# Kernel tuning notes

Measured on AMD Instinct MI355X. Metric: run time of the kernel, lower is better.

## Reference

```python
import math
import jax
import jax.numpy as jnp
from jax import lax


D_MODEL = 1024
BATCH = 8
SEQ = 4096
DEPTH = 2

GRID_W = 64
CTX_LEN = 256
N_BRANCH = 3
MIX_W = 512
SHORT_CONV = 4
DN_H = 4
DN_DK = 128
DN_DV = MIX_W // DN_H
DN_W = DN_H * DN_DK
DN_CHUNK = 64
LRU_W = MIX_W
LRU_G = 8
LRU_BS = LRU_W // LRU_G
LRU_C = 8.0
DA_H = 4
DA_D = 64
DA_DV = MIX_W // DA_H
DA_QW = DA_H * 2 * DA_D
ATTN_BLOCK = 128
ROPE_BASE = 10000.0
ROPE_NF = DA_D // 4
D_FF = -(-8 * D_MODEL // (3 * 256)) * 256
SPLIT = (DN_W, DN_W, DN_H * DN_DV, DN_H * DN_DV, 2 * DN_H, 2 * DN_H, LRU_W, LRU_W, DA_QW, DA_QW, DA_H * DA_DV, N_BRANCH * D_MODEL)
IN_COLS = sum(SPLIT)


def rmsnorm(x, w, eps=1e-6):
    xf = x.astype(jnp.float32)
    y = xf * lax.rsqrt(jnp.mean(xf * xf, axis=-1, keepdims=True) + eps) * w.astype(jnp.float32)
    return y.astype(x.dtype)


def l2norm(x, eps=1e-6):
    xf = x.astype(jnp.float32)
    return xf * lax.rsqrt(jnp.sum(xf * xf, axis=-1, keepdims=True) + eps)


def modulate(h, shift, scale):
    return h * (1.0 + scale[:, None]) + shift[:, None]


def split_cols(p):
    out, start = [], 0
    for size in SPLIT:
        out.append(p[..., start:start + size])
        start += size
    return out


def flip_t(t):
    return jnp.flip(t, axis=1)


def ident_t(t):
    return t


def centred_dwconv(x, w):
    K = w.shape[0]
    left = (K - 1) // 2
    T = x.shape[1]
    xp = jnp.pad(x, ((0, 0), (left, K - 1 - left), (0, 0)))
    y = xp[:, 0:T] * w[0]
    for j in range(1, K):
        y = y + xp[:, j:j + T] * w[j]
    return y


def axial_angles(n_tokens):
    rows = n_tokens // GRID_W
    row = jnp.repeat(jnp.arange(rows, dtype=jnp.float32), GRID_W)
    col = jnp.tile(jnp.arange(GRID_W, dtype=jnp.float32), rows)
    inv = ROPE_BASE ** (-jnp.arange(ROPE_NF, dtype=jnp.float32) / ROPE_NF)
    return jnp.stack([row[:, None] * inv, col[:, None] * inv], axis=1)


def rope_2d(x, rope_cs):
    cos, sin = rope_cs
    B, T, H, Dh = x.shape
    xr = x.astype(jnp.float32).reshape(B, T, H, 2, 2, Dh // 4)
    x1, x2 = xr[..., 0, :], xr[..., 1, :]
    cos = cos[None, :, None]
    sin = sin[None, :, None]
    out = jnp.stack([x1 * cos - x2 * sin, x2 * cos + x1 * sin], axis=-2)
    return out.reshape(B, T, H, Dh).astype(x.dtype)


def gated_delta_chunked(q, k, v, g, beta, s0):
    B, T, H, DK = q.shape
    DV = v.shape[-1]
    C = DN_CHUNK
    N = T // C

    def to_chunks(t):
        t = t.astype(jnp.float32).reshape((B, N, C, H) + t.shape[3:])
        return jnp.moveaxis(t, (1, 3), (0, 2))

    q = to_chunks(q) * (DK ** -0.5)
    k = to_chunks(k)
    v = to_chunks(v)
    beta = to_chunks(beta)
    g = jnp.cumsum(to_chunks(g), axis=-1)
    incl = jnp.tril(jnp.ones((C, C), dtype=bool))
    strict = jnp.tril(jnp.ones((C, C), dtype=bool), -1)
    diff = g[..., :, None] - g[..., None, :]
    decay = jnp.where(incl, jnp.exp(jnp.where(incl, diff, 0.0)), 0.0)
    kb = k * beta[..., None]
    lower = jnp.where(strict, jnp.einsum('nbhid,nbhjd->nbhij', kb, k) * decay, 0.0)
    a_mat = lower + jnp.eye(C, dtype=jnp.float32)
    w = lax.linalg.triangular_solve(a_mat, kb * jnp.exp(g)[..., None], left_side=True, lower=True, unit_diagonal=True)
    u = lax.linalg.triangular_solve(a_mat, v * beta[..., None], left_side=True, lower=True, unit_diagonal=True)
    qk = jnp.where(incl, jnp.einsum('nbhid,nbhjd->nbhij', q, k) * decay, 0.0)
    q_in = q * jnp.exp(g)[..., None]
    k_out = k * jnp.exp(g[..., -1:] - g)[..., None]
    g_end = jnp.exp(g[..., -1])

    def step(s, inp):
        q_n, w_n, u_n, qk_n, ko_n, ge_n = inp
        v_new = u_n - jnp.einsum('bhck,bhkv->bhcv', w_n, s)
        o = jnp.einsum('bhck,bhkv->bhcv', q_n, s) + jnp.einsum('bhij,bhjv->bhiv', qk_n, v_new)
        s = s * ge_n[..., None, None] + jnp.einsum('bhck,bhcv->bhkv', ko_n, v_new)
        return s, o

    s_fin, o = lax.scan(step, s0.astype(jnp.float32), (q_in, w, u, qk, k_out, g_end))
    o = jnp.moveaxis(o, (0, 2), (1, 3)).reshape(B, T, H, DV)
    return o, s_fin


def deltanet_branch(pc, pl, conv_w, a_log, dt_bias, out_norm, need_ctx):
    def prep(q, k, v, a, b):
        B, T, _ = q.shape
        qkv = jax.nn.silu(centred_dwconv(jnp.concatenate([q, k, v], axis=-1), conv_w))
        q, k, v = jnp.split(qkv, [DN_W, 2 * DN_W], axis=-1)
        q = l2norm(q.reshape(B, T, DN_H, DN_DK))
        k = l2norm(k.reshape(B, T, DN_H, DN_DK))
        v = v.reshape(B, T, DN_H, DN_DV)
        g = -jnp.exp(a_log.astype(jnp.float32)) * jax.nn.softplus(a.reshape(B, T, 2, DN_H).astype(jnp.float32) + dt_bias.astype(jnp.float32))
        bt = jax.nn.sigmoid(b.reshape(B, T, 2, DN_H).astype(jnp.float32))
        return q, k, v, g, bt

    qc, kc, vc, gc, bc = prep(pc[0], pc[1], pc[2], pc[4], pc[5])
    ql, kl, vl, gl, bl = prep(pl[0], pl[1], pl[2], pl[4], pl[5])
    B = ql.shape[0]
    outs_c, outs_l = [], []
    for d in range(2):
        f = flip_t if d else ident_t
        s0 = jnp.zeros((B, DN_H, DN_DK, DN_DV), jnp.float32)
        oc, s_ctx = gated_delta_chunked(f(qc), f(kc), f(vc), f(gc[:, :, d]), f(bc[:, :, d]), s0)
        ol, _ = gated_delta_chunked(f(ql), f(kl), f(vl), f(gl[:, :, d]), f(bl[:, :, d]), s_ctx)
        outs_c.append(f(oc))
        outs_l.append(f(ol))

    def finish(o, z):
        B, T = z.shape[:2]
        o = rmsnorm(o, out_norm) * jax.nn.silu(z.reshape(B, T, DN_H, DN_DV).astype(jnp.float32))
        return o.reshape(B, T, DN_H * DN_DV).astype(z.dtype)

    y_l = finish(outs_l[0] + outs_l[1], pl[3])
    y_c = finish(outs_c[0] + outs_c[1], pc[3]) if need_ctx else None
    return y_c, y_l


def rglru_coeffs(xb, wa, ba, wi, bi, lam):
    B, T, W = xb.shape
    xg = xb.reshape(B, T, LRU_G, LRU_BS)
    r = jax.nn.sigmoid((jnp.einsum('btgi,gij->btgj', xg, wa).reshape(B, T, W) + ba).astype(jnp.float32))
    i = jax.nn.sigmoid((jnp.einsum('btgi,gij->btgj', xg, wi).reshape(B, T, W) + bi).astype(jnp.float32))
    log_a = -LRU_C * r * jax.nn.softplus(-lam.astype(jnp.float32))
    a = jnp.exp(log_a)
    b = jnp.sqrt(1.0 - jnp.exp(2.0 * log_a)) * (i * xb.astype(jnp.float32))
    return a, b


def linear_scan(a, b, h0):
    def combine(e1, e2):
        a1, b1 = e1
        a2, b2 = e2
        return a1 * a2, a2 * b1 + b2
    a_cum, b_cum = lax.associative_scan(combine, (a, b), axis=1)
    return b_cum + a_cum * h0[:, None, :]


def rglru_branch(pc, pl, conv_w, conv_b, wa, ba, wi, bi, lam, need_ctx):
    xc = centred_dwconv(pc[0], conv_w) + conv_b
    xl = centred_dwconv(pl[0], conv_w) + conv_b
    B = xl.shape[0]
    hs_c, hs_l = [], []
    for d in range(2):
        f = flip_t if d else ident_t
        a, b = rglru_coeffs(f(xc), wa[d], ba[d], wi[d], bi[d], lam[d])
        h_c = linear_scan(a, b, jnp.zeros((B, LRU_W), jnp.float32))
        a, b = rglru_coeffs(f(xl), wa[d], ba[d], wi[d], bi[d], lam[d])
        h_l = linear_scan(a, b, h_c[:, -1])
        hs_c.append(f(h_c))
        hs_l.append(f(h_l))

    def finish(h, y):
        return (h * jax.nn.gelu(y.astype(jnp.float32))).astype(y.dtype)

    y_l = finish(hs_l[0] + hs_l[1], pl[1])
    y_c = finish(hs_c[0] + hs_c[1], pc[1]) if need_ctx else None
    return y_c, y_l


def diff_attend(q1, q2, k1, k2, v, lam):
    scale = DA_D ** -0.5
    s1 = jnp.einsum('bqhd,bkhd->bhqk', q1.astype(jnp.float32), k1) * scale
    s2 = jnp.einsum('bqhd,bkhd->bhqk', q2.astype(jnp.float32), k2) * scale
    p = jax.nn.softmax(s1, axis=-1) - lam * jax.nn.softmax(s2, axis=-1)
    return jnp.einsum('bhqk,bkhv->bqhv', p, v)


def diffattn_branch(pc, pl, rope_cs, lam_vecs, sub_norm, lam_init, need_ctx):
    def heads(q, k, v):
        B, T, _ = q.shape
        q = q.reshape(B, T, DA_H, 2, DA_D)
        k = k.reshape(B, T, DA_H, 2, DA_D)
        return q[..., 0, :], q[..., 1, :], k[..., 0, :], k[..., 1, :], v.reshape(B, T, DA_H, DA_DV)

    q1c, q2c, k1c, k2c, vc = heads(pc[0], pc[1], pc[2])
    q1l, q2l, k1l, k2l, vl = heads(pl[0], pl[1], pl[2])
    q1l = rope_2d(q1l, rope_cs)
    q2l = rope_2d(q2l, rope_cs)
    k1l = rope_2d(k1l, rope_cs)
    k2l = rope_2d(k2l, rope_cs)
    lv = lam_vecs.astype(jnp.float32)
    lam = jnp.exp(jnp.sum(lv[0] * lv[1])) - jnp.exp(jnp.sum(lv[2] * lv[3])) + lam_init
    k1c32, k2c32, vc32 = k1c.astype(jnp.float32), k2c.astype(jnp.float32), vc.astype(jnp.float32)
    k1 = jnp.concatenate([k1c32, k1l.astype(jnp.float32)], axis=1)
    k2 = jnp.concatenate([k2c32, k2l.astype(jnp.float32)], axis=1)
    v = jnp.concatenate([vc32, vl.astype(jnp.float32)], axis=1)
    B, T = q1l.shape[:2]
    nb = T // ATTN_BLOCK

    def blocks(t):
        return jnp.moveaxis(t.reshape(B, nb, ATTN_BLOCK, DA_H, DA_D), 1, 0)

    o_l = lax.map(lambda qq: diff_attend(qq[0], qq[1], k1, k2, v, lam), (blocks(q1l), blocks(q2l)))
    o_l = jnp.moveaxis(o_l, 0, 1).reshape(B, T, DA_H, DA_DV)

    def finish(o, like):
        o = rmsnorm(o, sub_norm, 1e-5) * (1.0 - lam_init)
        return o.reshape(o.shape[0], o.shape[1], DA_H * DA_DV).astype(like.dtype)

    y_l = finish(o_l, pl[2])
    if need_ctx:
        y_c = finish(diff_attend(q1c, q2c, k1c32, k2c32, vc32, lam), pc[2])
    else:
        y_c = None
    return y_c, y_l


def merge_branches(ya, yb, yc, gate_logits, w_branch, w_out):
    B, T, _ = ya.shape
# ... rest of the reference not shown
```

## Files before the change

kernel.hip:

```cpp
#include <hip/hip_runtime.h>
#include <hip/hip_cooperative_groups.h>
#include <cstdio>
#include <cstdint>
namespace cg = cooperative_groups;

#ifndef MEGA
#define MEGA 1
#endif

typedef unsigned short bf16_t;
typedef short bf16x8 __attribute__((ext_vector_type(8)));
typedef float f32x4 __attribute__((ext_vector_type(4)));
typedef unsigned u32x4 __attribute__((ext_vector_type(4)));
typedef unsigned u32x2 __attribute__((ext_vector_type(2)));
#define DEV __device__ __forceinline__

constexpr int D = 1024, NB = 8, SEQ = 4096, CTXL = 256, SB = 4352, MR = NB * SB, PW = 4096, DFF = 2816;
constexpr int C_DNQ = 0, C_DNK = 512, C_DNV = 1024, C_DNZ = 1536, C_LX = 2048, C_LG = 2560, C_DAQ = 3072, C_DAK = 3584;
constexpr int NIN = 4736;
constexpr int GLD = 80;

enum { I_X = 0, I_C, I_CTX, I_CCTX, I_WMOD, I_BMOD, I_NMIX, I_NFFN, I_WIN, I_DNCONV, I_DNALOG, I_DNDT, I_DNNORM, I_LCW, I_LCB,
       I_LWA, I_LBA, I_LWI, I_LBI, I_LLAM, I_DALAM, I_DANORM, I_WBR, I_WOUT, I_WFG, I_WFU, I_WFD, I_NFIN };

constexpr size_t al256(size_t x) { return (x + 255) & ~(size_t)255; }
constexpr size_t O_CTL = 0;
constexpr size_t O_MOD = 4096;
constexpr size_t O_ROPE = al256(O_MOD + (size_t)2 * 9 * 6144 * 4);
constexpr size_t O_WT = al256(O_ROPE + 64 * 16 * 2 * 4);
constexpr size_t W_IN = 0, W_GATE = W_IN + (size_t)NIN * 1024, W_BR = W_GATE + (size_t)3072 * 1024, W_OUT = W_BR + (size_t)3 * 1024 * 512,
                 W_GU = W_OUT + (size_t)1024 * 1024, W_DN = W_GU + (size_t)5632 * 1024, W_END = W_DN + (size_t)1024 * 2816;
constexpr size_t O_HCTX = al256(O_WT + W_END * 2);
constexpr size_t O_U = al256(O_HCTX + (size_t)2048 * 1024 * 4);
constexpr size_t O_P = al256(O_U + (size_t)MR * 1024 * 2);
constexpr size_t O_AB = al256(O_P + (size_t)MR * PW * 2);
constexpr size_t O_TA = al256(O_AB + (size_t)MR * 16 * 4);
constexpr size_t O_TA2 = al256(O_TA + (size_t)MR * 512 * 2);
constexpr size_t O_VT = al256(O_TA2 + (size_t)MR * 512 * 2);
constexpr size_t WS_END = al256(O_VT + (size_t)MR * 512 * 2);

constexpr int LDS_BYTES = 140 * 1024;

struct Params {
    const float* in[28];
    float* out;
    unsigned char* ws;
};

DEV int get_tid() { int t = threadIdx.x; asm volatile("" : "+v"(t)); return t; }
DEV float bf2f(bf16_t h) { return __uint_as_float(((unsigned)h) << 16); }
DEV bf16_t f2bf(float f) { unsigned u = __float_as_uint(f); u += 0x7fffu + ((u >> 16) & 1u); return (bf16_t)(u >> 16); }
typedef float f32x2_ __attribute__((ext_vector_type(2)));
typedef __bf16 bf16x2_ __attribute__((ext_vector_type(2)));
DEV unsigned pack2(float a, float b) { const f32x2_ v = {a, b}; return __builtin_bit_cast(unsigned, __builtin_convertvector(v, bf16x2_)); }
DEV float sigm(float x) { return __builtin_amdgcn_rcpf(1.f + __expf(-x)); }
DEV float silu(float x) { return x * __builtin_amdgcn_rcpf(1.f + __expf(-x)); }
DEV float softplus(float x) { return x > 20.f ? x : log1pf(expf(x)); }
DEV float softplus_fast(float x) { const float e = __expf(x); return x > 15.f ? x : (e < 0.01f ? e * (1.f - e * (0.5f - e * 0.33333333f)) : __logf(1.f + e)); }
DEV float gelu_tanh(float x) { float u = 0.7978845608028654f * (x + 0.044715f * x * x * x); float t = 1.f - 2.f * __builtin_amdgcn_rcpf(1.f + __expf(2.f * u)); return 0.5f * x * (1.f + t); }
DEV f32x4 mfma16(bf16x8 a, bf16x8 b, f32x4 c) { return __builtin_amdgcn_mfma_f32_16x16x32_bf16(a, b, c, 0, 0, 0); }
DEV void mfma16a(f32x4& c, bf16x8 a, bf16x8 b) { asm volatile("v_mfma_f32_16x16x32_bf16 %0, %1, %2, %0" : "+a"(c) : "v"(a), "v"(b)); }
DEV float lo16(unsigned v) { return __uint_as_float(v << 16); }
DEV float hi16(unsigned v) { return __uint_as_float(v & 0xffff0000u); }

DEV bf16_t* wsb(const Params& p, size_t off) { return (bf16_t*)(p.ws + off); }
DEV float* wsf(const Params& p, size_t off) { return (float*)(p.ws + off); }
DEV float* hrow(const Params& p, int r) { int b = r / SB, s = r - b * SB; return s < CTXL ? wsf(p, O_HCTX) + (size_t)(b * CTXL + s) * D : p.out + (size_t)(b * SEQ + s - CTXL) * D; }
DEV const float* xrow(const Params& p, int r) { int b = r / SB, s = r - b * SB; return s < CTXL ? p.in[I_CTX] + (size_t)(b * CTXL + s) * D : p.in[I_X] + (size_t)(b * SEQ + s - CTXL) * D; }
DEV int modrow(int r) { int b = r / SB, s = r - b * SB; return s < CTXL ? 8 : b; }

template <int MT, int NT>
DEV void gemm_core(const bf16_t* __restrict__ A, int lda, const bf16_t* __restrict__ Bt, int ldb, int K, f32x4 (&acc)[MT][NT], bf16_t* smem_) {
    constexpr int SA = 32 * MT * GLD, SBB = 32 * NT * GLD;
    bf16_t* sA = smem_; bf16_t* sB = smem_ + 2 * SA;
    const int tid = get_tid(), lane = tid & 63, wv = tid >> 6, wr = wv >> 1, wc = wv & 1, l15 = lane & 15, quad = lane >> 4;
    const int lr = tid >> 3, lc = (tid & 7) * 8;
    u32x4 ra0[MT], rb0[NT], ra1[MT], rb1[NT];
    const bf16_t* Ap = A + (size_t)lr * lda + lc;
    const bf16_t* Bp = Bt + (size_t)lr * ldb + lc;
    const int nk = K >> 6;
#define GLOAD(RA, RB, KT) { const int ko_ = (KT) * 64; _Pragma("unroll") for (int i = 0; i < MT; ++i) RA[i] = *(const u32x4*)(Ap + (size_t)(32 * i) * lda + ko_); \
                            _Pragma("unroll") for (int i = 0; i < NT; ++i) RB[i] = *(const u32x4*)(Bp + (size_t)(32 * i) * ldb + ko_); }
#define LSTORE(RA, RB, BUF) { _Pragma("unroll") for (int i = 0; i < MT; ++i) *(u32x4*)(sA + (BUF) * SA + (lr + 32 * i) * GLD + lc) = RA[i]; \
                              _Pragma("unroll") for (int i = 0; i < NT; ++i) *(u32x4*)(sB + (BUF) * SBB + (lr + 32 * i) * GLD + lc) = RB[i]; }
#define COMPUTE(BUF) { _Pragma("unroll") for (int ks = 0; ks < 2; ++ks) { bf16x8 af[MT], bfr[NT]; \
        _Pragma("unroll") for (int mt = 0; mt < MT; ++mt) af[mt] = *(const bf16x8*)(sA + (BUF) * SA + (wr * MT * 16 + mt * 16 + l15) * GLD + ks * 32 + quad * 8); \
        _Pragma("unroll") for (int nt = 0; nt < NT; ++nt) bfr[nt] = *(const bf16x8*)(sB + (BUF) * SBB + (wc * NT * 16 + nt * 16 + l15) * GLD + ks * 32 + quad * 8); \
        _Pragma("unroll") for (int mt = 0; mt < MT; ++mt) _Pragma("unroll") for (int nt = 0; nt < NT; ++nt) mfma16a(acc[mt][nt], af[mt], bfr[nt]); } }
    GLOAD(ra0, rb0, 0);
    GLOAD(ra1, rb1, 1);
    __syncthreads();
    LSTORE(ra0, rb0, 0);
    GLOAD(ra0, rb0, 2);
    __syncthreads();
    int kt = 0;
#pragma unroll 1
    for (; kt + 4 < nk; kt += 2) {
        COMPUTE(0);
        LSTORE(ra1, rb1, 1);
        GLOAD(ra1, rb1, kt + 3);
        __syncthreads();
        COMPUTE(1);
        LSTORE(ra0, rb0, 0);
        GLOAD(ra0, rb0, kt + 4);
        __syncthreads();
    }
    COMPUTE(0);
    LSTORE(ra1, rb1, 1);
    GLOAD(ra1, rb1, kt + 3);
    __syncthreads();
    COMPUTE(1);
    LSTORE(ra0, rb0, 0);
    __syncthreads();
    COMPUTE(0);
    LSTORE(ra1, rb1, 1);
    __syncthreads();
    COMPUTE(1);
    __syncthreads();
#undef GLOAD
#undef LSTORE
#undef COMPUTE
    asm volatile("s_nop 15\n\ts_nop 15" ::: "memory");
}
template <int MT, int NT>
DEV void gemm_core1(const bf16_t* __restrict__ A, int lda, const bf16_t* __restrict__ Bt, int ldb, int K, f32x4 (&acc)[MT][NT], bf16_t* sA, bf16_t* sB) {
    const int tid = get_tid(), lane = tid & 63, wv = tid >> 6, wr = wv >> 1, wc = wv & 1, l15 = lane & 15, quad = lane >> 4;
    const int lr = tid >> 3, lc = (tid & 7) * 8;
    u32x4 ra[MT], rb[NT];
    const bf16_t* Ap = A + (size_t)lr * lda + lc;
    const bf16_t* Bp = Bt + (size_t)lr * ldb + lc;
#pragma unroll
    for (int i = 0; i < MT; ++i) ra[i] = *(const u32x4*)(Ap + (size_t)(32 * i) * lda);
#pragma unroll
    for (int i = 0; i < NT; ++i) rb[i] = *(const u32x4*)(Bp + (size_t)(32 * i) * ldb);
    const int nk = K >> 6;
    for (int kt = 0; kt < nk; ++kt) {
        __syncthreads();
#pragma unroll
        for (int i = 0; i < MT; ++i) *(u32x4*)(sA + (lr + 32 * i) * GLD + lc) = ra[i];
#pragma unroll
        for (int i = 0; i < NT; ++i) *(u32x4*)(sB + (lr + 32 * i) * GLD + lc) = rb[i];
        __syncthreads();
        if (kt + 1 < nk) {
            const int ko = (kt + 1) * 64;
#pragma unroll
            for (int i = 0; i < MT; ++i) ra[i] = *(const u32x4*)(Ap + (size_t)(32 * i) * lda + ko);
#pragma unroll
            for (int i = 0; i < NT; ++i) rb[i] = *(const u32x4*)(Bp + (size_t)(32 * i) * ldb + ko);
        }
#pragma unroll
        for (int ks = 0; ks < 2; ++ks) {
            bf16x8 af[MT], bfr[NT];
#pragma unroll
            for (int mt = 0; mt < MT; ++mt) af[mt] = *(const bf16x8*)(sA + (wr * MT * 16 + mt * 16 + l15) * GLD + ks * 32 + quad * 8);
#pragma unroll
            for (int nt = 0; nt < NT; ++nt) bfr[nt] = *(const bf16x8*)(sB + (wc * NT * 16 + nt * 16 + l15) * GLD + ks * 32 + quad * 8);
#pragma unroll
            for (int mt = 0; mt < MT; ++mt)
#pragma unroll
                for (int nt = 0; nt < NT; ++nt) mfma16a(acc[mt][nt], af[mt], bfr[nt]);
        }
    }
    asm volatile("s_nop 15\n\ts_nop 15" ::: "memory");
}
template <int MT, int NT>
DEV void zero_acc(f32x4 (&acc)[MT][NT]) {
#pragma unroll
    for (int mt = 0; mt < MT; ++mt)
#pragma unroll
        for (int nt = 0; nt < NT; ++nt) acc[mt][nt] = (f32x4){0.f, 0.f, 0.f, 0.f};
}

DEV void phase_mod(const Params& p, unsigned char* smem) {
    float* s_s = (float*)smem;
    float* red = s_s + 9 * 1024;
    const int tid = get_tid();
    bool loaded = false;
    for (int it = blockIdx.x; it < 2 * 96; it += gridDim.x) {
        if (!loaded) {
            for (int e = tid; e < 9 * 1024; e += 256) { float v = e < 8192 ? p.in[I_C][e] : p.in[I_CCTX][e - 8192]; s_s[e] = silu(v); }
            loaded = true;
        }
        __syncthreads();
        const int l = it / 96, cg_ = it % 96, cq = tid & 63, kq = tid >> 6, col = cg_ * 64 + cq;
        float acc[9];
#pragma unroll
        for (int r = 0; r < 9; ++r) acc[r] = 0.f;
        const float* wp = p.in[I_WMOD] + ((size_t)l * 1024 + kq * 256) * 6144 + col;
#pragma unroll 8
        for (int k = 0; k < 256; ++k) {
            float wv = wp[(size_t)k * 6144];
#pragma unroll
            for (int r = 0; r < 9; ++r) acc[r] += s_s[r * 1024 + kq * 256 + k] * wv;
        }
#pragma unroll
        for (int r = 0; r < 9; ++r) red[(kq * 9 + r) * 64 + cq] = acc[r];
        __syncthreads();
        for (int e = tid; e < 9 * 64; e += 256) {
            int r = e >> 6, c2 = e & 63;
            float v = red[(0 * 9 + r) * 64 + c2] + red[(1 * 9 + r) * 64 + c2] + red[(2 * 9 + r) * 64 + c2] + red[(3 * 9 + r) * 64 + c2];
            wsf(p, O_MOD)[((size_t)l * 9 + r) * 6144 + cg_ * 64 + c2] = v + p.in[I_BMOD][l * 6144 + cg_ * 64 + c2];
        }
        __syncthreads();
    }
}
DEV void phase_rope(const Params& p) {
    if (blockIdx.x == (gridDim.x - 1)) {
        for (int e = threadIdx.x; e < 1024; e += 256) {
            int pos = e >> 4, i = e & 15;
            float inv = powf(10000.f, -(float)i / 16.f);
            float ang = (float)pos * inv;
            float n = rintf(ang * 0.15915494309189535f);
            float r = fmaf(-n, 6.28125f, ang);
            r = fmaf(-n, 1.9353071795864769e-3f, r);
            wsf(p, O_ROPE)[e * 2] = cosf(r);
            wsf(p, O_ROPE)[e * 2 + 1] = sinf(r);
        }
    }
}
DEV void wconv_tile(const float* src0, const float* src1, int lds_, int K, bf16_t* dst, int kind, int kt, int nt, bf16_t* tile) {
    const int tid = get_tid();
    const int kk = tid >> 2, grp = tid & 3;
    const int n0 = nt * 64, k0 = kt * 64;
    const int ng = n0 + grp * 16;
    const float* src = src0; int sc;
    if (kind == 0) { sc = ng < 2048 ? ng : (ng < 4608 ? ng + 16 : (ng < 4624 ? 2048 : -1)); }
    else if (kind == 1) { sc = 4624 + ng; }
    else if (kind == 2) { sc = ng; }
    else { int gd = ng >> 4; src = (gd & 1) ? src1 : src0; sc = (gd >> 1) * 16; }
    __syncthreads();
    if (sc >= 0) {
        const float4* sp = (const float4*)(src + (size_t)(k0 + kk) * lds_ + sc);
#pragma unroll
        for (int q = 0; q < 4; ++q) { float4 v = sp[q]; int e = grp * 16 + q * 4;
            tile[(e + 0) * GLD + kk] = f2bf(v.x); tile[(e + 1) * GLD + kk] = f2bf(v.y); tile[(e + 2) * GLD + kk] = f2bf(v.z); tile[(e + 3) * GLD + kk] = f2bf(v.w); }
    } else {
#pragma unroll
        for (int e = 0; e < 16; ++e) tile[(grp * 16 + e) * GLD + kk] = 0;
    }
    __syncthreads();
    const int n = tid >> 2, kseg = (tid & 3) * 16;
    u32x4 a = *(const u32x4*)(tile + n * GLD + kseg), b = *(const u32x4*)(tile + n * GLD + kseg + 8);
    bf16_t* dp = dst + (size_t)(n0 + n) * K + k0 + kseg;
// ... 24 lines not shown
    for (int o = 32; o >= 1; o >>= 1) ss += __shfl_xor(ss, o);
    const float rstd = rsqrtf(ss * (1.f / D) + 1e-6f);
    bf16_t* up = wsb(p, O_U) + (size_t)r * D;
#pragma unroll
    for (int i = 0; i < 4; ++i) {
        const int c = i * 256 + lane * 4;
        float4 w4 = *(const float4*)(nw + c), sh = *(const float4*)(md + c), sc = *(const float4*)(md + D + c);
        float a = v[i].x * rstd * w4.x * (1.f + sc.x) + sh.x, b = v[i].y * rstd * w4.y * (1.f + sc.y) + sh.y;
        float c2 = v[i].z * rstd * w4.z * (1.f + sc.z) + sh.z, d = v[i].w * rstd * w4.w * (1.f + sc.w) + sh.w;
        u32x2 o; o.x = pack2(a, b); o.y = pack2(c2, d);
        *(u32x2*)(up + c) = o;
    }
}
DEV void phase_norm(const Params& p, int l, int which, bool first, bool skip_ctx) {
    const int tid_ = get_tid(); const int lane = tid_ & 63, wv = tid_ >> 6;
    for (int r = blockIdx.x * 4 + wv; r < MR; r += gridDim.x * 4) {
        if (skip_ctx && (r % SB) < CTXL) continue;
        norm_row(p, l, which, first, r, lane);
    }
}
DEV void phase_fin_norm(const Params& p, int l, bool first, bool skip_ctx) {
    const int tid_ = get_tid(); const int lane = tid_ & 63, wv = tid_ >> 6;
    const float* dnn = p.in[I_DNNORM] + l * 128;
    for (int r = blockIdx.x * 4 + wv; r < MR; r += gridDim.x * 4) {
        if (skip_ctx && (r % SB) < CTXL) continue;
        norm_row(p, l, 0, first, r, lane);
        bf16_t* ta = wsb(p, O_TA) + (size_t)r * 512 + lane * 8;
        const bf16_t* tb = wsb(p, O_TA2) + (size_t)r * 512 + lane * 8;
        const bf16_t* zz = wsb(p, O_P) + (size_t)r * PW + C_DNZ + lane * 8;
        u32x4 a = *(const u32x4*)ta, b = *(const u32x4*)tb, z = *(const u32x4*)zz;
        float o[8]; float ss = 0.f;
#pragma unroll
        for (int i = 0; i < 4; ++i) { o[2 * i] = lo16(a[i]) + lo16(b[i]); o[2 * i + 1] = hi16(a[i]) + hi16(b[i]); ss += o[2 * i] * o[2 * i] + o[2 * i + 1] * o[2 * i + 1]; }
#pragma unroll
        for (int of = 8; of >= 1; of >>= 1) ss += __shfl_xor(ss, of);
        const float rstd = rsqrtf(ss * (1.f / 128.f) + 1e-6f);
        const int dv0 = (lane & 15) * 8;
        u32x4 y;
#pragma unroll
        for (int i = 0; i < 4; ++i) {
            float y0 = o[2 * i] * rstd * dnn[dv0 + 2 * i] * silu(lo16(z[i]));
            float y1 = o[2 * i + 1] * rstd * dnn[dv0 + 2 * i + 1] * silu(hi16(z[i]));
            y[i] = pack2(y0, y1);
        }
        *(u32x4*)ta = y;
    }
}
DEV void phase_final(const Params& p) {
    const int tid_ = get_tid(); const int lane = tid_ & 63, wv = tid_ >> 6;
    const float* nw = p.in[I_NFIN];
    for (int r = blockIdx.x * 4 + wv; r < NB * SEQ; r += gridDim.x * 4) {
        float* h = p.out + (size_t)r * D;
        float4 v[4]; float ss = 0.f;
#pragma unroll
        for (int i = 0; i < 4; ++i) { v[i] = *(const float4*)(h + i * 256 + lane * 4); ss += v[i].x * v[i].x + v[i].y * v[i].y + v[i].z * v[i].z + v[i].w * v[i].w; }
#pragma unroll
        for (int o = 32; o >= 1; o >>= 1) ss += __shfl_xor(ss, o);
        const float rstd = rsqrtf(ss * (1.f / D) + 1e-6f);
#pragma unroll
        for (int i = 0; i < 4; ++i) {
            const int c = i * 256 + lane * 4;
            float4 w4 = *(const float4*)(nw + c);
            float4 o4; o4.x = v[i].x * rstd * w4.x; o4.y = v[i].y * rstd * w4.y; o4.z = v[i].z * rstd * w4.z; o4.w = v[i].w * rstd * w4.w;
            *(float4*)(h + c) = o4;
        }
    }
}

struct TileIter {
    int nn, total, nloc, L;
    DEV TileIter(int nm, int nn_) { nn = nn_; total = nm * nn_; nloc = gridDim.x >> 3; L = (blockIdx.x & 7) * nloc + (blockIdx.x >> 3); }
    DEV bool valid() const { return L < total; }
    DEV bool more() const { return (L - (int)(blockIdx.x >> 3)) < total; }
    DEV void next() { L += 8 * nloc; }
    DEV void get(int& tm, int& tn) const { const int pn = 4 * nn, panel = L / pn, rem = L - panel * pn; tn = rem >> 2; tm = panel * 4 + (rem & 3); }
};
DEV void phase_g1(const Params& p, unsigned char* smem) {
    bf16_t* sA = (bf16_t*)smem;
    const int tid = get_tid(), lane = tid & 63, wv = tid >> 6, wr = wv >> 1, wc = wv & 1, l15 = lane & 15, quad = lane >> 4;
    const bf16_t* U = wsb(p, O_U); const bf16_t* W = wsb(p, O_WT) + W_IN;
    bf16_t* P = wsb(p, O_P);
    const float* rope = wsf(p, O_ROPE);
    constexpr int NTN = NIN / 128;
    for (TileIter ti(MR / 256, NTN); ti.valid(); ti.next()) {
        int tm, tn; ti.get(tm, tn);
        const int row0 = tm * 256, col0 = tn * 128;
        f32x4 acc[8][4]; zero_acc(acc);
        gemm_core<8, 4>(U + (size_t)row0 * D, D, W + (size_t)col0 * D, D, D, acc, sA);
        if (tn < 24) {
#pragma unroll
            for (int mt = 0; mt < 8; ++mt)
#pragma unroll
                for (int nt = 0; nt < 4; ++nt)
#pragma unroll
                    for (int j = 0; j < 4; ++j) {
                        if (nt == 0 && j == 0) __builtin_amdgcn_sched_barrier(0);
                        const int row = row0 + wr * 128 + mt * 16 + quad * 4 + j, col = col0 + wc * 64 + nt * 16 + l15;
                        P[(size_t)row * PW + col] = f2bf(acc[mt][nt][j]);
                    }
        } else if (tn < 32) {
            const float qs = tn < 28 ? 0.125f : 1.f;
#pragma unroll
            for (int mt = 0; mt < 8; ++mt)
#pragma unroll
                for (int j = 0; j < 4; ++j) {
                    if (j == 0) __builtin_amdgcn_sched_barrier(0);
                    const int row = row0 + wr * 128 + mt * 16 + quad * 4 + j;
                    const int s = row % SB;
                    float c0 = 1.f, s0 = 0.f, c1 = 1.f, s1 = 0.f;
                    if (s >= CTXL) { const int tt = s - CTXL, pr = tt >> 6, pc = tt & 63;
                        c0 = rope[(pr * 16 + l15) * 2]; s0 = rope[(pr * 16 + l15) * 2 + 1]; c1 = rope[(pc * 16 + l15) * 2]; s1 = rope[(pc * 16 + l15) * 2 + 1]; }
                    const float x1 = acc[mt][0][j], x2 = acc[mt][1][j], y1 = acc[mt][2][j], y2 = acc[mt][3][j];
                    bf16_t* pp = P + (size_t)row * PW + col0 + wc * 64 + l15;
                    pp[0] = f2bf((x1 * c0 - x2 * s0) * qs);
                    pp[16] = f2bf((x2 * c0 + x1 * s0) * qs);
                    pp[32] = f2bf((y1 * c1 - y2 * s1) * qs);
                    pp[48] = f2bf((y2 * c1 + y1 * s1) * qs);
                }
        } else if (tn < 36) {
            bf16_t* VT = wsb(p, O_VT);
            const int b = row0 / SB, sbase = row0 - b * SB;
#pragma unroll
            for (int mt = 0; mt < 8; ++mt)
#pragma unroll
                for (int nt = 0; nt < 4; ++nt) {
                    if (nt == 0) __builtin_amdgcn_sched_barrier(0);
                    const int cc = col0 - 4096 + wc * 64 + nt * 16 + l15;
                    const int s = sbase + wr * 128 + mt * 16 + quad * 4;
                    u32x2 o; o.x = pack2(acc[mt][nt][0], acc[mt][nt][1]); o.y = pack2(acc[mt][nt][2], acc[mt][nt][3]);
                    *(u32x2*)(VT + ((size_t)(b * 512 + cc)) * SB + s) = o;
                }
        } else {
            if (wc == 0) {
                float* AB = wsf(p, O_AB);
#pragma unroll
                for (int mt = 0; mt < 8; ++mt)
#pragma unroll
                    for (int j = 0; j < 4; ++j) {
                        const int row = row0 + wr * 128 + mt * 16 + quad * 4 + j;
                        AB[(size_t)row * 16 + l15] = acc[mt][0][j];
                    }
            }
        }
    }
}

DEV int rowtile0(int ti, bool latent_only) { if (!latent_only) return ti * 256; int b = ti >> 4, tt = ti & 15; return b * SB + CTXL + tt * 256; }
DEV int sgcol(int n, int c) { return n < 2 ? n * 1024 + c : (c < 512 ? 2048 + c : 3584 + (c - 512)); }

DEV void phase_gate(const Params& p, bool latent_only, unsigned char* smem) {
    bf16_t* sA = (bf16_t*)smem;
    const int tid = get_tid(), lane = tid & 63, wv = tid >> 6, wr = wv >> 1, wc = wv & 1, l15 = lane & 15, quad = lane >> 4;
    const bf16_t* U = wsb(p, O_U); const bf16_t* W = wsb(p, O_WT) + W_GATE;
    bf16_t* P = wsb(p, O_P);
    const int nrt = latent_only ? 128 : 136;
    for (TileIter ti(nrt, 24); ti.valid(); ti.next()) {
        int tm, tn; ti.get(tm, tn);
        const int row0 = rowtile0(tm, latent_only);
        f32x4 acc[8][4]; zero_acc(acc);
        gemm_core<8, 4>(U + (size_t)row0 * D, D, W + (size_t)tn * 128 * D, D, D, acc, sA);
        const int dcol0 = sgcol(tn >> 3, (tn & 7) * 128);
        bf16_t* ip = P + (size_t)(row0 + tid) * PW + dcol0;
#pragma unroll
        for (int mt = 0; mt < 8; ++mt) {
            __builtin_amdgcn_sched_barrier(0);
#pragma unroll
            for (int hf = 0; hf < 2; ++hf) {
                u32x4 o;
                o[0] = pack2(sigm(acc[mt][2 * hf][0]), sigm(acc[mt][2 * hf][1])); o[1] = pack2(sigm(acc[mt][2 * hf][2]), sigm(acc[mt][2 * hf][3]));
                o[2] = pack2(sigm(acc[mt][2 * hf + 1][0]), sigm(acc[mt][2 * hf + 1][1])); o[3] = pack2(sigm(acc[mt][2 * hf + 1][2]), sigm(acc[mt][2 * hf + 1][3]));
                *(u32x4*)(ip + (mt * 2 + hf) * 8) = o;
            }
        }
    }
}

DEV void phase_merge(const Params& p, bool latent_only, unsigned char* smem) {
    bf16_t* sA = (bf16_t*)smem;
    const int tid = get_tid(), lane = tid & 63, wv = tid >> 6, wr = wv >> 1, wc = wv & 1, l15 = lane & 15, quad = lane >> 4;
    const bf16_t* W = wsb(p, O_WT);
    const bf16_t* P = wsb(p, O_P);
    bf16_t* U = wsb(p, O_U);
    const int nrt = latent_only ? 128 : 136;
    for (TileIter ti(nrt, 8); ti.valid(); ti.next()) {
        int tm, tn; ti.get(tm, tn);
        const int row0 = rowtile0(tm, latent_only), col0 = tn * 128;
        f32x4 m[8][4]; zero_acc(m);
#pragma unroll 1
        for (int n = 0; n < 3; ++n) {
            f32x4 au[8][4]; zero_acc(au);
            const bf16_t* Y; int ldy;
            if (n == 0) { Y = wsb(p, O_TA) + (size_t)row0 * 512; ldy = 512; }
            else if (n == 1) { Y = P + (size_t)row0 * PW + C_LG; ldy = PW; }
            else { Y = P + (size_t)row0 * PW + C_DAQ; ldy = PW; }
            const int sc0 = sgcol(n, col0);
            u32x4 sg[16];
            const bf16_t* ip = P + (size_t)(row0 + tid) * PW + sc0;
#pragma unroll
            for (int q = 0; q < 16; ++q) sg[q] = *(const u32x4*)(ip + q * 8);
            gemm_core1<8, 4>(Y, ldy, W + W_BR + ((size_t)n * 1024 + col0) * 512, 512, 512, au, sA, sA + 256 * GLD);
#pragma unroll
            for (int mt = 0; mt < 8; ++mt)
#pragma unroll
                for (int nt = 0; nt < 4; ++nt) {
                    const unsigned g01 = sg[mt * 2 + (nt >> 1)][(nt & 1) * 2], g23 = sg[mt * 2 + (nt >> 1)][(nt & 1) * 2 + 1];
                    m[mt][nt][0] += lo16(g01) * au[mt][nt][0]; m[mt][nt][1] += hi16(g01) * au[mt][nt][1];
                    m[mt][nt][2] += lo16(g23) * au[mt][nt][2]; m[mt][nt][3] += hi16(g23) * au[mt][nt][3];
                }
        }
#pragma unroll
        for (int mt = 0; mt < 8; ++mt)
#pragma unroll
            for (int nt = 0; nt < 4; ++nt)
#pragma unroll
                for (int j = 0; j < 4; ++j) {
                    if (nt == 0 && j == 0) __builtin_amdgcn_sched_barrier(0);
                    const int row = row0 + wr * 128 + mt * 16 + quad * 4 + j, col = col0 + wc * 64 + nt * 16 + l15;
                    U[(size_t)row * D + col] = f2bf(m[mt][nt][j]);
                }
    }
}

DEV void phase_resid(const Params& p, int l, const bf16_t* A, int lda, const bf16_t* Wt, int K, int chunk, bool first, bool latent_only, unsigned char* smem) {
    bf16_t* sA = (bf16_t*)smem;
    const int tid = get_tid(), lane = tid & 63, wv = tid >> 6, wr = wv >> 1, wc = wv & 1, l15 = lane & 15, quad = lane >> 4;
    const int nrt = latent_only ? 128 : 136;
    for (TileIter ti(nrt, 8); ti.valid(); ti.next()) {
        int tm, tn; ti.get(tm, tn);
        const int row0 = rowtile0(tm, latent_only), col0 = tn * 128;
        f32x4 acc[8][4]; zero_acc(acc);
        gemm_core<8, 4>(A + (size_t)row0 * lda, lda, Wt + (size_t)col0 * K, K, K, acc, sA);
        const float* md = wsf(p, O_MOD) + ((size_t)l * 9 + modrow(row0)) * 6144 + chunk * D;
        const float* hs0 = first ? xrow(p, row0) : hrow(p, row0);
        float* hd0 = hrow(p, row0);
#pragma unroll
        for (int mt = 0; mt < 8; ++mt)
#pragma unroll
            for (int j = 0; j < 4; ++j) {
                if (j == 0) __builtin_amdgcn_sched_barrier(0);
                const int rl = wr * 128 + mt * 16 + quad * 4 + j;
                const float* hs = hs0 + (size_t)rl * D;
                float* hd = hd0 + (size_t)rl * D;
#pragma unroll
                for (int nt = 0; nt < 4; ++nt) { const int col = col0 + wc * 64 + nt * 16 + l15; hd[col] = hs[col] + md[col] * acc[mt][nt][j]; }
            }
    }
}
DEV void phase_gu(const Params& p, bool latent_only, unsigned char* smem) {
    bf16_t* sA = (bf16_t*)smem;
    const int tid = get_tid(), lane = tid & 63, wv = tid >> 6, wr = wv >> 1, wc = wv & 1, l15 = lane & 15, quad = lane >> 4;
    const bf16_t* U = wsb(p, O_U); const bf16_t* W = wsb(p, O_WT) + W_GU;
    bf16_t* P = wsb(p, O_P);
    const int nrt = latent_only ? 128 : 136;
    for (TileIter ti(nrt, 44); ti.valid(); ti.next()) {
        int tm, tn; ti.get(tm, tn);
        const int row0 = rowtile0(tm, latent_only);
        f32x4 acc[8][4]; zero_acc(acc);
        gemm_core<8, 4>(U + (size_t)row0 * D, D, W + (size_t)tn * 128 * D, D, D, acc, sA);
#pragma unroll
        for (int mt = 0; mt < 8; ++mt)
#pragma unroll
            for (int pr = 0; pr < 2; ++pr)
#pragma unroll
                for (int j = 0; j < 4; ++j) {
                    if (pr == 0 && j == 0) __builtin_amdgcn_sched_barrier(0);
                    const int row = row0 + wr * 128 + mt * 16 + quad * 4 + j, hc = (tn * 4 + wc * 2 + pr) * 16 + l15;
                    P[(size_t)row * PW + hc] = f2bf(silu(acc[mt][2 * pr][j]) * acc[mt][2 * pr + 1][j]);
                }
    }
}

DEV int chunk_of(int dir, int n) { return dir ? (n < 4 ? 3 - n : 71 - n) : n; }

typedef float f32x2 __attribute__((ext_vector_type(2)));
DEV void dn_solve(const float* __restrict__ Lt_s0, const bf16_t* __restrict__ colp, const float* __restrict__ mulp0, const float sg, bf16_t* __restrict__ outp) {
    int vz = 0; asm volatile("" : "+v"(vz));
    const float* __restrict__ Lt_s = Lt_s0 + vz; const float* __restrict__ mulp = mulp0 + vz;
    f32x2 X0, X1, X2, X3, X4, X5, X6, X7, X8, X9, X10, X11, X12, X13, X14, X15, X16, X17, X18, X19, X20, X21, X22, X23, X24, X25, X26, X27, X28, X29, X30, X31;
    f32x4 La0, La1, La2, La3, La4, La5, La6, La7, La8, La9, La10, La11, La12, La13, La14, La15, Lb0, Lb1, Lb2, Lb3, Lb4, Lb5, Lb6, Lb7, Lb8, Lb9, Lb10, Lb11, Lb12, Lb13, Lb14, Lb15;
    X0 = (f32x2){bf2f(colp[0]) * mulp[0], bf2f(colp[136]) * mulp[1]};
    X1 = (f32x2){bf2f(colp[272]) * mulp[2], bf2f(colp[408]) * mulp[3]};
    X2 = (f32x2){bf2f(colp[544]) * mulp[4], bf2f(colp[680]) * mulp[5]};
    X3 = (f32x2){bf2f(colp[816]) * mulp[6], bf2f(colp[952]) * mulp[7]};
    X4 = (f32x2){bf2f(colp[1088]) * mulp[8], bf2f(colp[1224]) * mulp[9]};
    X5 = (f32x2){bf2f(colp[1360]) * mulp[10], bf2f(colp[1496]) * mulp[11]};
    X6 = (f32x2){bf2f(colp[1632]) * mulp[12], bf2f(colp[1768]) * mulp[13]};
    X7 = (f32x2){bf2f(colp[1904]) * mulp[14], bf2f(colp[2040]) * mulp[15]};
    X8 = (f32x2){bf2f(colp[2176]) * mulp[16], bf2f(colp[2312]) * mulp[17]};
    X9 = (f32x2){bf2f(colp[2448]) * mulp[18], bf2f(colp[2584]) * mulp[19]};
    X10 = (f32x2){bf2f(colp[2720]) * mulp[20], bf2f(colp[2856]) * mulp[21]};
    X11 = (f32x2){bf2f(colp[2992]) * mulp[22], bf2f(colp[3128]) * mulp[23]};
    X12 = (f32x2){bf2f(colp[3264]) * mulp[24], bf2f(colp[3400]) * mulp[25]};
    X13 = (f32x2){bf2f(colp[3536]) * mulp[26], bf2f(colp[3672]) * mulp[27]};
    X14 = (f32x2){bf2f(colp[3808]) * mulp[28], bf2f(colp[3944]) * mulp[29]};
    X15 = (f32x2){bf2f(colp[4080]) * mulp[30], bf2f(colp[4216]) * mulp[31]};
    X16 = (f32x2){bf2f(colp[4352]) * mulp[32], bf2f(colp[4488]) * mulp[33]};
    X17 = (f32x2){bf2f(colp[4624]) * mulp[34], bf2f(colp[4760]) * mulp[35]};
    X18 = (f32x2){bf2f(colp[4896]) * mulp[36], bf2f(colp[5032]) * mulp[37]};
    X19 = (f32x2){bf2f(colp[5168]) * mulp[38], bf2f(colp[5304]) * mulp[39]};
    X20 = (f32x2){bf2f(colp[5440]) * mulp[40], bf2f(colp[5576]) * mulp[41]};
    X21 = (f32x2){bf2f(colp[5712]) * mulp[42], bf2f(colp[5848]) * mulp[43]};
    X22 = (f32x2){bf2f(colp[5984]) * mulp[44], bf2f(colp[6120]) * mulp[45]};
    X23 = (f32x2){bf2f(colp[6256]) * mulp[46], bf2f(colp[6392]) * mulp[47]};
    X24 = (f32x2){bf2f(colp[6528]) * mulp[48], bf2f(colp[6664]) * mulp[49]};
    X25 = (f32x2){bf2f(colp[6800]) * mulp[50], bf2f(colp[6936]) * mulp[51]};
    X26 = (f32x2){bf2f(colp[7072]) * mulp[52], bf2f(colp[7208]) * mulp[53]};
    X27 = (f32x2){bf2f(colp[7344]) * mulp[54], bf2f(colp[7480]) * mulp[55]};
    X28 = (f32x2){bf2f(colp[7616]) * mulp[56], bf2f(colp[7752]) * mulp[57]};
    X29 = (f32x2){bf2f(colp[7888]) * mulp[58], bf2f(colp[8024]) * mulp[59]};
    X30 = (f32x2){bf2f(colp[8160]) * mulp[60], bf2f(colp[8296]) * mulp[61]};
    X31 = (f32x2){bf2f(colp[8432]) * mulp[62], bf2f(colp[8568]) * mulp[63]};
    La0 = *(const f32x4*)(Lt_s + 0);
    La1 = *(const f32x4*)(Lt_s + 4);
    La2 = *(const f32x4*)(Lt_s + 8);
    La3 = *(const f32x4*)(Lt_s + 12);
    La4 = *(const f32x4*)(Lt_s + 16);
    La5 = *(const f32x4*)(Lt_s + 20);
    La6 = *(const f32x4*)(Lt_s + 24);
    La7 = *(const f32x4*)(Lt_s + 28);
    La8 = *(const f32x4*)(Lt_s + 32);
    La9 = *(const f32x4*)(Lt_s + 36);
    La10 = *(const f32x4*)(Lt_s + 40);
    La11 = *(const f32x4*)(Lt_s + 44);
    La12 = *(const f32x4*)(Lt_s + 48);
    La13 = *(const f32x4*)(Lt_s + 52);
    La14 = *(const f32x4*)(Lt_s + 56);
    La15 = *(const f32x4*)(Lt_s + 60);
    Lb0 = *(const f32x4*)(Lt_s + 68);
    Lb1 = *(const f32x4*)(Lt_s + 72);
    Lb2 = *(const f32x4*)(Lt_s + 76);
    Lb3 = *(const f32x4*)(Lt_s + 80);
    Lb4 = *(const f32x4*)(Lt_s + 84);
    Lb5 = *(const f32x4*)(Lt_s + 88);
    Lb6 = *(const f32x4*)(Lt_s + 92);
    Lb7 = *(const f32x4*)(Lt_s + 96);
    Lb8 = *(const f32x4*)(Lt_s + 100);
    Lb9 = *(const f32x4*)(Lt_s + 104);
    Lb10 = *(const f32x4*)(Lt_s + 108);
    Lb11 = *(const f32x4*)(Lt_s + 112);
    Lb12 = *(const f32x4*)(Lt_s + 116);
    Lb13 = *(const f32x4*)(Lt_s + 120);
    Lb14 = *(const f32x4*)(Lt_s + 124);
    Lb15 = *(const f32x4*)(Lt_s + 128);
    __builtin_amdgcn_sched_barrier(0);
    { const float xj = X0[0]; const f32x2 xj2 = (f32x2){xj, xj};
      X0 -= (f32x2){La0[0], La0[1]} * xj2;
      X1 -= (f32x2){La0[2], La0[3]} * xj2;
      X2 -= (f32x2){La1[0], La1[1]} * xj2;
      X3 -= (f32x2){La1[2], La1[3]} * xj2;
      X4 -= (f32x2){La2[0], La2[1]} * xj2;
      X5 -= (f32x2){La2[2], La2[3]} * xj2;
// ... 2416 lines not shown
```

Before: 8.609 ms.

## Swap MFMA operands to transpose accumulator layout for vectorized epilogue stores

After: 8.146 ms. 1.06x faster.

```diff
diff --git a/kernel.hip b/kernel.hip
--- a/kernel.hip
+++ b/kernel.hip
@@ -86,7 +86,7 @@
 #define COMPUTE(BUF) { _Pragma("unroll") for (int ks = 0; ks < 2; ++ks) { bf16x8 af[MT], bfr[NT]; \
         _Pragma("unroll") for (int mt = 0; mt < MT; ++mt) af[mt] = *(const bf16x8*)(sA + (BUF) * SA + (wr * MT * 16 + mt * 16 + l15) * GLD + ks * 32 + quad * 8); \
         _Pragma("unroll") for (int nt = 0; nt < NT; ++nt) bfr[nt] = *(const bf16x8*)(sB + (BUF) * SBB + (wc * NT * 16 + nt * 16 + l15) * GLD + ks * 32 + quad * 8); \
-        _Pragma("unroll") for (int mt = 0; mt < MT; ++mt) _Pragma("unroll") for (int nt = 0; nt < NT; ++nt) mfma16a(acc[mt][nt], af[mt], bfr[nt]); } }
+        _Pragma("unroll") for (int mt = 0; mt < MT; ++mt) _Pragma("unroll") for (int nt = 0; nt < NT; ++nt) mfma16a(acc[mt][nt], bfr[nt], af[mt]); } }
     GLOAD(ra0, rb0, 0);
     GLOAD(ra1, rb1, 1);
     __syncthreads();
@@ -158,7 +158,7 @@
 #pragma unroll
             for (int mt = 0; mt < MT; ++mt)
 #pragma unroll
-                for (int nt = 0; nt < NT; ++nt) mfma16a(acc[mt][nt], af[mt], bfr[nt]);
+                for (int nt = 0; nt < NT; ++nt) mfma16a(acc[mt][nt], bfr[nt], af[mt]);
         }
     }
     asm volatile("s_nop 15\n\ts_nop 15" ::: "memory");
@@ -349,64 +349,66 @@
     bf16_t* P = wsb(p, O_P);
     const float* rope = wsf(p, O_ROPE);
     constexpr int NTN = NIN / 128;
+    const int wr0_ = wr, wc0_ = wc, l150_ = l15, quad0_ = quad;
     for (TileIter ti(MR / 256, NTN); ti.valid(); ti.next()) {
         int tm, tn; ti.get(tm, tn);
         const int row0 = tm * 256, col0 = tn * 128;
         f32x4 acc[8][4]; zero_acc(acc);
         gemm_core<8, 4>(U + (size_t)row0 * D, D, W + (size_t)col0 * D, D, D, acc, sA);
+        int tz = 0; asm volatile("" : "+v"(tz));
+        const int wr = wr0_ + tz, wc = wc0_ + tz, l15 = l150_ + tz, quad = quad0_ + tz;
         if (tn < 24) {
 #pragma unroll
-            for (int mt = 0; mt < 8; ++mt)
-#pragma unroll
-                for (int nt = 0; nt < 4; ++nt)
-#pragma unroll
-                    for (int j = 0; j < 4; ++j) {
-                        if (nt == 0 && j == 0) __builtin_amdgcn_sched_barrier(0);
-                        const int row = row0 + wr * 128 + mt * 16 + quad * 4 + j, col = col0 + wc * 64 + nt * 16 + l15;
-                        P[(size_t)row * PW + col] = f2bf(acc[mt][nt][j]);
-                    }
+            for (int mt = 0; mt < 8; ++mt) {
+                __builtin_amdgcn_sched_barrier(0);
+                bf16_t* pp = P + (size_t)(row0 + wr * 128 + mt * 16 + l15) * PW + col0 + wc * 64 + quad * 4;
+#pragma unroll
+                for (int nt = 0; nt < 4; ++nt) { u32x2 o; o.x = pack2(acc[mt][nt][0], acc[mt][nt][1]); o.y = pack2(acc[mt][nt][2], acc[mt][nt][3]); *(u32x2*)(pp + nt * 16) = o; }
+            }
         } else if (tn < 32) {
             const float qs = tn < 28 ? 0.125f : 1.f;
 #pragma unroll
-            for (int mt = 0; mt < 8; ++mt)
-#pragma unroll
-                for (int j = 0; j < 4; ++j) {
-                    if (j == 0) __builtin_amdgcn_sched_barrier(0);
-                    const int row = row0 + wr * 128 + mt * 16 + quad * 4 + j;
-                    const int s = row % SB;
-                    float c0 = 1.f, s0 = 0.f, c1 = 1.f, s1 = 0.f;
-                    if (s >= CTXL) { const int tt = s - CTXL, pr = tt >> 6, pc = tt & 63;
-                        c0 = rope[(pr * 16 + l15) * 2]; s0 = rope[(pr * 16 + l15) * 2 + 1]; c1 = rope[(pc * 16 + l15) * 2]; s1 = rope[(pc * 16 + l15) * 2 + 1]; }
-                    const float x1 = acc[mt][0][j], x2 = acc[mt][1][j], y1 = acc[mt][2][j], y2 = acc[mt][3][j];
-                    bf16_t* pp = P + (size_t)row * PW + col0 + wc * 64 + l15;
-                    pp[0] = f2bf((x1 * c0 - x2 * s0) * qs);
-                    pp[16] = f2bf((x2 * c0 + x1 * s0) * qs);
-                    pp[32] = f2bf((y1 * c1 - y2 * s1) * qs);
-                    pp[48] = f2bf((y2 * c1 + y1 * s1) * qs);
-                }
+            for (int mt = 0; mt < 8; ++mt) {
+                __builtin_amdgcn_sched_barrier(0);
+                const int row = row0 + wr * 128 + mt * 16 + l15;
+                const int s_ = row % SB;
+                f32x4 ca = {1.f, 1.f, 1.f, 1.f}, sa = {0.f, 0.f, 0.f, 0.f}, cb = {1.f, 1.f, 1.f, 1.f}, sb = {0.f, 0.f, 0.f, 0.f};
+                if (s_ >= CTXL) { const int tt = s_ - CTXL, pr = tt >> 6, pc = tt & 63;
+                    const f32x4 r0 = *(const f32x4*)(rope + (pr * 16 + quad * 4) * 2), r1 = *(const f32x4*)(rope + (pr * 16 + quad * 4) * 2 + 4);
+                    const f32x4 r2 = *(const f32x4*)(rope + (pc * 16 + quad * 4) * 2), r3 = *(const f32x4*)(rope + (pc * 16 + quad * 4) * 2 + 4);
+                    ca = (f32x4){r0[0], r0[2], r1[0], r1[2]}; sa = (f32x4){r0[1], r0[3], r1[1], r1[3]};
+                    cb = (f32x4){r2[0], r2[2], r3[0], r3[2]}; sb = (f32x4){r2[1], r2[3], r3[1], r3[3]}; }
+                const f32x4 x1 = acc[mt][0], x2 = acc[mt][1], y1 = acc[mt][2], y2 = acc[mt][3];
+                const f32x4 o0 = (x1 * ca - x2 * sa) * qs, o1 = (x2 * ca + x1 * sa) * qs, o2 = (y1 * cb - y2 * sb) * qs, o3 = (y2 * cb + y1 * sb) * qs;
+                bf16_t* pp = P + (size_t)row * PW + col0 + wc * 64 + quad * 4;
+                u32x2 o; o.x = pack2(o0[0], o0[1]); o.y = pack2(o0[2], o0[3]); *(u32x2*)(pp) = o;
+                o.x = pack2(o1[0], o1[1]); o.y = pack2(o1[2], o1[3]); *(u32x2*)(pp + 16) = o;
+                o.x = pack2(o2[0], o2[1]); o.y = pack2(o2[2], o2[3]); *(u32x2*)(pp + 32) = o;
+                o.x = pack2(o3[0], o3[1]); o.y = pack2(o3[2], o3[3]); *(u32x2*)(pp + 48) = o;
+            }
         } else if (tn < 36) {
             bf16_t* VT = wsb(p, O_VT);
             const int b = row0 / SB, sbase = row0 - b * SB;
 #pragma unroll
-            for (int mt = 0; mt < 8; ++mt)
+            for (int mt = 0; mt < 8; ++mt) {
+                __builtin_amdgcn_sched_barrier(0);
+                const int s_ = sbase + wr * 128 + mt * 16 + l15;
+                const int vi0 = (b * 512 + col0 - 4096 + wc * 64 + quad * 4) * SB + s_;
 #pragma unroll
                 for (int nt = 0; nt < 4; ++nt) {
-                    if (nt == 0) __builtin_amdgcn_sched_barrier(0);
-                    const int cc = col0 - 4096 + wc * 64 + nt * 16 + l15;
-                    const int s = sbase + wr * 128 + mt * 16 + quad * 4;
-                    u32x2 o; o.x = pack2(acc[mt][nt][0], acc[mt][nt][1]); o.y = pack2(acc[mt][nt][2], acc[mt][nt][3]);
-                    *(u32x2*)(VT + ((size_t)(b * 512 + cc)) * SB + s) = o;
+                    const unsigned p01 = pack2(acc[mt][nt][0], acc[mt][nt][1]), p23 = pack2(acc[mt][nt][2], acc[mt][nt][3]);
+                    VT[vi0 + (nt * 16 + 0) * SB] = (bf16_t)(p01 & 0xffffu); VT[vi0 + (nt * 16 + 1) * SB] = (bf16_t)(p01 >> 16);
+                    VT[vi0 + (nt * 16 + 2) * SB] = (bf16_t)(p23 & 0xffffu); VT[vi0 + (nt * 16 + 3) * SB] = (bf16_t)(p23 >> 16);
                 }
+            }
         } else {
             if (wc == 0) {
                 float* AB = wsf(p, O_AB);
 #pragma unroll
-                for (int mt = 0; mt < 8; ++mt)
-#pragma unroll
-                    for (int j = 0; j < 4; ++j) {
-                        const int row = row0 + wr * 128 + mt * 16 + quad * 4 + j;
-                        AB[(size_t)row * 16 + l15] = acc[mt][0][j];
-                    }
+                for (int mt = 0; mt < 8; ++mt) {
+                    const int row = row0 + wr * 128 + mt * 16 + l15;
+                    *(f32x4*)(AB + (size_t)row * 16 + quad * 4) = acc[mt][0];
+                }
             }
         }
     }
@@ -476,15 +478,12 @@
                 }
         }
 #pragma unroll
-        for (int mt = 0; mt < 8; ++mt)
-#pragma unroll
-            for (int nt = 0; nt < 4; ++nt)
-#pragma unroll
-                for (int j = 0; j < 4; ++j) {
-                    if (nt == 0 && j == 0) __builtin_amdgcn_sched_barrier(0);
-                    const int row = row0 + wr * 128 + mt * 16 + quad * 4 + j, col = col0 + wc * 64 + nt * 16 + l15;
-                    U[(size_t)row * D + col] = f2bf(m[mt][nt][j]);
-                }
+        for (int mt = 0; mt < 8; ++mt) {
+            __builtin_amdgcn_sched_barrier(0);
+            bf16_t* up = U + (size_t)(row0 + wr * 128 + mt * 16 + l15) * D + col0 + wc * 64 + quad * 4;
+#pragma unroll
+            for (int nt = 0; nt < 4; ++nt) { u32x2 o; o.x = pack2(m[mt][nt][0], m[mt][nt][1]); o.y = pack2(m[mt][nt][2], m[mt][nt][3]); *(u32x2*)(up + nt * 16) = o; }
+        }
     }
 }
 
@@ -497,20 +496,19 @@
         const int row0 = rowtile0(tm, latent_only), col0 = tn * 128;
         f32x4 acc[8][4]; zero_acc(acc);
         gemm_core<8, 4>(A + (size_t)row0 * lda, lda, Wt + (size_t)col0 * K, K, K, acc, sA);
-        const float* md = wsf(p, O_MOD) + ((size_t)l * 9 + modrow(row0)) * 6144 + chunk * D;
+        const float* md = wsf(p, O_MOD) + ((size_t)l * 9 + modrow(row0)) * 6144 + chunk * D + col0 + wc * 64 + quad * 4;
         const float* hs0 = first ? xrow(p, row0) : hrow(p, row0);
         float* hd0 = hrow(p, row0);
-#pragma unroll
-        for (int mt = 0; mt < 8; ++mt)
-#pragma unroll
-            for (int j = 0; j < 4; ++j) {
-                if (j == 0) __builtin_amdgcn_sched_barrier(0);
-                const int rl = wr * 128 + mt * 16 + quad * 4 + j;
-                const float* hs = hs0 + (size_t)rl * D;
-                float* hd = hd0 + (size_t)rl * D;
-#pragma unroll
-                for (int nt = 0; nt < 4; ++nt) { const int col = col0 + wc * 64 + nt * 16 + l15; hd[col] = hs[col] + md[col] * acc[mt][nt][j]; }
-            }
+        f32x4 mg[4];
+#pragma unroll
+        for (int nt = 0; nt < 4; ++nt) mg[nt] = *(const f32x4*)(md + nt * 16);
+#pragma unroll
+        for (int mt = 0; mt < 8; ++mt) {
+            __builtin_amdgcn_sched_barrier(0);
+            const size_t ro = (size_t)(wr * 128 + mt * 16 + l15) * D + col0 + wc * 64 + quad * 4;
+#pragma unroll
+            for (int nt = 0; nt < 4; ++nt) { const f32x4 h = *(const f32x4*)(hs0 + ro + nt * 16); *(f32x4*)(hd0 + ro + nt * 16) = h + mg[nt] * acc[mt][nt]; }
+        }
     }
 }
 DEV void phase_gu(const Params& p, bool latent_only, unsigned char* smem) {
@@ -525,15 +523,16 @@
         f32x4 acc[8][4]; zero_acc(acc);
         gemm_core<8, 4>(U + (size_t)row0 * D, D, W + (size_t)tn * 128 * D, D, D, acc, sA);
 #pragma unroll
-        for (int mt = 0; mt < 8; ++mt)
-#pragma unroll
-            for (int pr = 0; pr < 2; ++pr)
-#pragma unroll
-                for (int j = 0; j < 4; ++j) {
-                    if (pr == 0 && j == 0) __builtin_amdgcn_sched_barrier(0);
-                    const int row = row0 + wr * 128 + mt * 16 + quad * 4 + j, hc = (tn * 4 + wc * 2 + pr) * 16 + l15;
-                    P[(size_t)row * PW + hc] = f2bf(silu(acc[mt][2 * pr][j]) * acc[mt][2 * pr + 1][j]);
-                }
+        for (int mt = 0; mt < 8; ++mt) {
+            __builtin_amdgcn_sched_barrier(0);
+            bf16_t* pp = P + (size_t)(row0 + wr * 128 + mt * 16 + l15) * PW + (tn * 4 + wc * 2) * 16 + quad * 4;
+#pragma unroll
+            for (int pr = 0; pr < 2; ++pr) {
+                const f32x4 g = acc[mt][2 * pr], u = acc[mt][2 * pr + 1];
+                u32x2 o; o.x = pack2(silu(g[0]) * u[0], silu(g[1]) * u[1]); o.y = pack2(silu(g[2]) * u[2], silu(g[3]) * u[3]);
+                *(u32x2*)(pp + pr * 16) = o;
+            }
+        }
     }
 }
 
```
